# Kernel tuning notes

Measured on AMD Instinct MI355X. Metric: run time of the kernel, lower is better.

Reference implementation:

```python
"""One layer of a bidirectional hybrid encoder trunk with parallel head groups (Hymba-style).

Inputs:
  x            (BATCH, SEQ, D_MODEL)  residual stream
  norm1_g      (D_MODEL,)             pre-mixer RMSNorm gain
  w_in         (D_MODEL, IN_COLS)     single combined input projection [q | k | v | pool]
  q_norm_g     (HEAD_DIM,)            per-head RMS gain for queries (QK-norm)
  k_norm_g     (HEAD_DIM,)            per-head RMS gain for keys (QK-norm)
  sink_logits  (N_HEADS,)             learned per-head attention sink logit
  pool_w       (N_POOL_GROUPS, POOL_GROUP_W, POOL_GROUP_W)  per-group linear maps of the pooling mixer
  pool_scale   (POOL_WIDTH,)          learned per-channel scale of the pooling mixer
  w_out        (MIX_WIDTH, D_MODEL)   single output projection over concatenated head groups
  norm2_g      (D_MODEL,)             pre-FFN RMSNorm gain
  w_gate, w_up (D_MODEL, D_FF)        SwiGLU input maps
  w_down       (D_FF, D_MODEL)        SwiGLU output map
Output: (BATCH, SEQ, D_MODEL)

Mixer A: windowed (+-128) grouped-query attention with ALiBi distance penalty, QK-norm and a
per-head sink logit, evaluated over banded 128-query blocks (each block sees its own and the two
neighbouring key blocks). Mixer B: multi-scale centred mean pooling (windows 2/4/8/16, cumulative
sum form, pads excluded from the mean) minus the token, per-group linear map, per-channel scale.
"""
import math
import jax, jax.numpy as jnp
from jax import lax

D_MODEL = 4096
BATCH = 1
SEQ = 8192
DEPTH = 1

HEAD_DIM = 128
N_HEADS = D_MODEL // (2 * HEAD_DIM)
N_KV_HEADS = 4
GROUP = N_HEADS // N_KV_HEADS
ATTN_WIDTH = N_HEADS * HEAD_DIM
KV_WIDTH = N_KV_HEADS * HEAD_DIM
WINDOW = 128
BLOCK = 128
POOL_WIDTH = D_MODEL - ATTN_WIDTH
POOL_WINDOWS = (2, 4, 8, 16)
N_POOL_GROUPS = len(POOL_WINDOWS)
POOL_GROUP_W = POOL_WIDTH // N_POOL_GROUPS
MIX_WIDTH = ATTN_WIDTH + POOL_WIDTH
IN_COLS = ATTN_WIDTH + 2 * KV_WIDTH + POOL_WIDTH
D_FF = int(math.ceil(8 * D_MODEL / 3 / 256)) * 256
RMS_EPS = 1e-6
NEG_INF = -1e30


def _rmsnorm(x, g):
    xf = x.astype(jnp.float32)
    y = xf * lax.rsqrt(jnp.mean(xf * xf, axis=-1, keepdims=True) + RMS_EPS)
    return (y * g.astype(jnp.float32)).astype(x.dtype)


def _alibi_slopes(n):
    return 2.0 ** (-8.0 * jnp.arange(1, n + 1, dtype=jnp.float32) / n)


def _banded_window_attention(q, k, v, sink_logits):
    B, S, H, D = q.shape
    n = S // BLOCK
    pad = ((0, 0), (BLOCK, BLOCK), (0, 0), (0, 0))
    kp = jnp.pad(k, pad).reshape(B, n + 2, BLOCK, N_KV_HEADS, D)
    vp = jnp.pad(v, pad).reshape(B, n + 2, BLOCK, N_KV_HEADS, D)
    kb = jnp.concatenate([kp[:, :-2], kp[:, 1:-1], kp[:, 2:]], axis=2)
    vb = jnp.concatenate([vp[:, :-2], vp[:, 1:-1], vp[:, 2:]], axis=2)
    qb = q.reshape(B, n, BLOCK, N_KV_HEADS, GROUP, D)
    s = jnp.einsum('bnqkgd,bnskd->bnkgqs', qb, kb,
                   preferred_element_type=jnp.float32)
    qi = jnp.arange(BLOCK)[:, None]
    kj = jnp.arange(3 * BLOCK)[None, :]
    dist = kj - BLOCK - qi
    kpos = jnp.arange(n)[:, None] * BLOCK - BLOCK + jnp.arange(3 * BLOCK)[None, :]
    valid = (jnp.abs(dist) <= WINDOW)[None] & ((kpos >= 0) & (kpos < S))[:, None, :]
    slopes = _alibi_slopes(N_HEADS).reshape(N_KV_HEADS, GROUP, 1, 1)
    bias = -slopes * jnp.abs(dist).astype(jnp.float32)
    logits = jnp.where(valid[None, :, None, None], s + bias[None, None], NEG_INF)
    sink = sink_logits.astype(jnp.float32).reshape(1, 1, N_KV_HEADS, GROUP, 1, 1)
    lse = jnp.logaddexp(jax.nn.logsumexp(logits, axis=-1, keepdims=True), sink)
    p = jnp.exp(logits - lse)
    o = jnp.einsum('bnkgqs,bnskd->bnqkgd', p.astype(v.dtype), vb)
    return o.reshape(B, S, H * D)


def _multiscale_pool(p, pool_w, pool_scale):
    B, S, _ = p.shape
    pf = p.astype(jnp.float32).reshape(B, S, N_POOL_GROUPS, POOL_GROUP_W)
    cs = jnp.concatenate([jnp.zeros((B, 1, N_POOL_GROUPS, POOL_GROUP_W), jnp.float32),
                          jnp.cumsum(pf, axis=1)], axis=1)
    t = jnp.arange(S)
    outs = []
    for gi, w in enumerate(POOL_WINDOWS):
        left = w // 2
        right = w - 1 - left
        lo = jnp.clip(t - left, 0, S)
        hi = jnp.clip(t + right + 1, 0, S)
        seg = cs[:, :, gi]
        win_sum = jnp.take(seg, hi, axis=1) - jnp.take(seg, lo, axis=1)
        cnt = (hi - lo).astype(jnp.float32)[None, :, None]
        outs.append(win_sum / cnt - pf[:, :, gi])
    u = jnp.stack(outs, axis=2).astype(p.dtype)
    y = jnp.einsum('bsgc,gcd->bsgd', u, pool_w).reshape(B, S, POOL_WIDTH)
    return y * pool_scale


def setup_inputs(seed: int = 0) -> dict:
    key = jax.random.key(seed)
    ks = jax.random.split(key, 13)
    f32 = jnp.float32
    nrm = lambda k, shape, fan_in: jax.random.normal(k, shape, f32) * (fan_in ** -0.5)
    return {
        "x": jax.random.normal(ks[0], (BATCH, SEQ, D_MODEL), f32),
        "norm1_g": 1.0 + 0.02 * jax.random.normal(ks[1], (D_MODEL,), f32),
        "w_in": nrm(ks[2], (D_MODEL, IN_COLS), D_MODEL),
        "q_norm_g": 1.0 + 0.02 * jax.random.normal(ks[3], (HEAD_DIM,), f32),
        "k_norm_g": 1.0 + 0.02 * jax.random.normal(ks[4], (HEAD_DIM,), f32),
        "sink_logits": 0.5 * jax.random.normal(ks[5], (N_HEADS,), f32),
        "pool_w": nrm(ks[6], (N_POOL_GROUPS, POOL_GROUP_W, POOL_GROUP_W), POOL_GROUP_W),
        "pool_scale": 1.0 + 0.02 * jax.random.normal(ks[7], (POOL_WIDTH,), f32),
        "w_out": nrm(ks[8], (MIX_WIDTH, D_MODEL), MIX_WIDTH),
        "norm2_g": 1.0 + 0.02 * jax.random.normal(ks[9], (D_MODEL,), f32),
        "w_gate": nrm(ks[10], (D_MODEL, D_FF), D_MODEL),
        "w_up": nrm(ks[11], (D_MODEL, D_FF), D_MODEL),
        "w_down": nrm(ks[12], (D_FF, D_MODEL), D_FF),
    }


def reference(x, norm1_g, w_in, q_norm_g, k_norm_g, sink_logits, pool_w, pool_scale,
              w_out, norm2_g, w_gate, w_up, w_down):
    B, S, _ = x.shape
    for _layer in range(DEPTH):
        h = _rmsnorm(x, norm1_g)
        proj = h @ w_in
        q = proj[..., :ATTN_WIDTH].reshape(B, S, N_HEADS, HEAD_DIM)
        k = proj[..., ATTN_WIDTH:ATTN_WIDTH + KV_WIDTH].reshape(B, S, N_KV_HEADS, HEAD_DIM)
        v = proj[..., ATTN_WIDTH + KV_WIDTH:ATTN_WIDTH + 2 * KV_WIDTH].reshape(B, S, N_KV_HEADS, HEAD_DIM)
        p = proj[..., ATTN_WIDTH + 2 * KV_WIDTH:]
        q = _rmsnorm(q, q_norm_g) * jnp.asarray(HEAD_DIM ** -0.5, q.dtype)
        k = _rmsnorm(k, k_norm_g)
        attn_out = _banded_window_attention(q, k, v, sink_logits)
        pool_out = _multiscale_pool(p, pool_w, pool_scale)
        mixed = jnp.concatenate([attn_out, pool_out], axis=-1)
        x = x + mixed @ w_out
        h2 = _rmsnorm(x, norm2_g)
        x = x + (jax.nn.silu(h2 @ w_gate) * (h2 @ w_up)) @ w_down
    return x
```

## Files before the change

kernel.hip:

```cpp
#include <hip/hip_runtime.h>
#include <hip/hip_cooperative_groups.h>
#include <cstdio>
#include <cstdint>
namespace cg = cooperative_groups;

#define LAS __attribute__((address_space(3)))
typedef unsigned short bf16_t;
typedef short bf16x8 __attribute__((ext_vector_type(8)));
typedef float f32x4 __attribute__((ext_vector_type(4)));
typedef float f32x16 __attribute__((ext_vector_type(16)));
typedef unsigned u32x4 __attribute__((ext_vector_type(4)));
typedef unsigned u32x2 __attribute__((ext_vector_type(2)));
typedef float f32x2_t __attribute__((ext_vector_type(2)));
typedef __bf16 bf16x2_t __attribute__((ext_vector_type(2)));

constexpr int SEQ = 8192, DM = 4096, HD = 128, NH = 16, NKV = 4, INC = 5120, DFF = 11008, PW = 2048, PGW = 512;
constexpr int QOFF = 0, KOFF = 2048, VOFF = 2560, POFF = 3072;
constexpr float EPS = 1e-6f;
constexpr float LOG2E = 1.4426950408889634f;

constexpr size_t MiB = 1u << 20;
constexpr size_t WS_WIN = 0 * MiB;
constexpr size_t WS_PWT = 40 * MiB;
constexpr size_t WS_WO = 42 * MiB;
constexpr size_t WS_WGU = 74 * MiB;
constexpr size_t WS_WD = 246 * MiB;
constexpr size_t WS_XN = 332 * MiB;
constexpr size_t WS_SSQ = 396 * MiB;
constexpr size_t WS_QKVP = 398 * MiB;
constexpr size_t WS_MIX = 478 * MiB;
constexpr size_t WS_U = 542 * MiB;
constexpr size_t WS_H = 398 * MiB;
constexpr size_t WS_CTL = 574 * MiB;
constexpr size_t CTL_BYTES = 16384;
constexpr size_t WS_END = 575 * MiB;

constexpr int LDS_BYTES = 147456;
constexpr int LDS_MISC = LDS_BYTES - 64;
constexpr int NWAVES = 8;
constexpr int P1_GEMM_CUS = 216;

__device__ __forceinline__ unsigned cvtpk(float lo, float hi) { f32x2_t v = {lo, hi}; bf16x2_t b = __builtin_convertvector(v, bf16x2_t); return __builtin_bit_cast(unsigned, b); }
__device__ __forceinline__ float bflo(unsigned w) { return __uint_as_float(w << 16); }
__device__ __forceinline__ float bfhi(unsigned w) { return __uint_as_float(w & 0xffff0000u); }
__device__ __forceinline__ void st16_wt(void* p, u32x4 v) { asm volatile("global_store_dwordx4 %0, %1, off sc1\n\ts_nop 1" :: "v"(p), "v"(v) : "memory"); }

#ifndef PG8_SP2_DEFAULT
#define PG8_SP2_DEFAULT true
#endif
namespace pg8 {
constexpr int BM = 256, BK = 64, HALF = 128, HTB = HALF * BK * 2, STAGE_BYTES = 8 * HTB, NXCD = 8, WGM = 8;
__host__ __device__ __forceinline__ int lds_byte(int r, int c) { const int st = (r >> 4) * 2 + (c >> 5), rr = r & 15, cc = c & 31, ob = rr * 64 + cc * 2; return st * 1024 + (ob ^ (((ob >> 9) & 1) << 5)); }
__host__ __device__ __forceinline__ void stage_rc(int b, int& R, int& C) { const int st = b / 1024, sb = b % 1024, swz = sb ^ (((sb >> 9) & 1) << 5); R = (st >> 1) * 16 + swz / 64; C = (st & 1) * 32 + (swz % 64) / 2; }
__host__ __device__ __forceinline__ int perm32(int rho) { const int n = rho >> 4, i = rho & 15; return 8 * (i >> 2) + 4 * n + (i & 3); }

struct Unit { int pm, pn; };
struct Gemm { const bf16_t* A; const bf16_t* Bt; int lda, ldb, K; long a_grp_stride; int a_grp_shift; };

struct StaticOrder {
    int nM, nN, nwg, G, c;
    __device__ void init(int M, int N, int G_, int c_) { nM = M / BM; nN = N / BM; nwg = nM * nN; G = G_; c = c_; }
    __device__ bool next(int i, Unit& u) const {
        const long L = (long)i * G + c; if (L >= nwg) return false;
        int wgid = (int)L; { const int q = nwg / NXCD, r = nwg % NXCD, xcd = wgid % NXCD, off = wgid / NXCD; wgid = (xcd < r ? xcd * (q + 1) : r * (q + 1) + (xcd - r) * q) + off; }
        const int nig = WGM * nN, gid = wgid / nig, fm = gid * WGM, gsz = (nM - fm) < WGM ? (nM - fm) : WGM;
        u.pm = fm + ((wgid % nig) % gsz); u.pn = (wgid % nig) / gsz; return true;
    }
};


struct EpiStore {
    bf16_t* O; int ldc;
    __device__ __forceinline__ void operator()(const f32x4 (&acc)[2][2][4][2], const Unit& u, int wr, int wc, int fr, int fq) const {
        const int row0 = u.pm * BM + wr * 64 + fr, col0 = u.pn * BM + wc * 32 + 8 * fq;
#pragma unroll
        for (int ai = 0; ai < 2; ++ai)
#pragma unroll
            for (int m = 0; m < 4; ++m) { bf16_t* rowp = O + (size_t)(row0 + ai * HALF + m * 16) * ldc + col0;
#pragma unroll
                for (int bj = 0; bj < 2; ++bj) { const f32x4 v0 = acc[ai][bj][m][0], v1 = acc[ai][bj][m][1];
                    u32x4 w; w.x = cvtpk(v0[0], v0[1]); w.y = cvtpk(v0[2], v0[3]); w.z = cvtpk(v1[0], v1[1]); w.w = cvtpk(v1[2], v1[3]);
                    *(u32x4*)(rowp + bj * HALF) = w; } }
    }
};
struct EpiPool {
    bf16_t* O; int ldc; int coloff; const float* scale;
    __device__ __forceinline__ void operator()(const f32x4 (&acc)[2][2][4][2], const Unit& u, int wr, int wc, int fr, int fq) const {
        const int row0 = u.pm * BM + wr * 64 + fr, col0 = u.pn * BM + wc * 32 + 8 * fq;
        f32x4 sv[2][2];
#pragma unroll
        for (int bj = 0; bj < 2; ++bj)
#pragma unroll
            for (int n = 0; n < 2; ++n) sv[bj][n] = *(const f32x4*)(scale + col0 + bj * HALF + 4 * n);
#pragma unroll
        for (int ai = 0; ai < 2; ++ai)
#pragma unroll
            for (int m = 0; m < 4; ++m) { bf16_t* rowp = O + (size_t)(row0 + ai * HALF + m * 16) * ldc + coloff + col0;
#pragma unroll
                for (int bj = 0; bj < 2; ++bj) { const f32x4 v0 = acc[ai][bj][m][0] * sv[bj][0], v1 = acc[ai][bj][m][1] * sv[bj][1];
                    u32x4 w; w.x = cvtpk(v0[0], v0[1]); w.y = cvtpk(v0[2], v0[3]); w.z = cvtpk(v1[0], v1[1]); w.w = cvtpk(v1[2], v1[3]);
                    *(u32x4*)(rowp + bj * HALF) = w; } }
    }
};
struct EpiWout {
    const float* X; bf16_t* xb; float* ssq;
    __device__ __forceinline__ void operator()(const f32x4 (&acc)[2][2][4][2], const Unit& u, int wr, int wc, int fr, int fq) const {
        const int row0 = u.pm * BM + wr * 64 + fr, col0 = u.pn * BM + wc * 32 + 8 * fq;
#pragma unroll
        for (int ai = 0; ai < 2; ++ai)
#pragma unroll
            for (int m = 0; m < 4; ++m) { const int row = row0 + ai * HALF + m * 16; const size_t off = (size_t)row * DM + col0; float s = 0.f;
#pragma unroll
                for (int bj = 0; bj < 2; ++bj) {
                    const f32x4 x0 = __builtin_nontemporal_load((const f32x4*)(X + off + bj * HALF)), x1 = __builtin_nontemporal_load((const f32x4*)(X + off + bj * HALF + 4));
                    const f32x4 v0 = acc[ai][bj][m][0] + x0, v1 = acc[ai][bj][m][1] + x1;
                    u32x4 w; w.x = cvtpk(v0[0], v0[1]); w.y = cvtpk(v0[2], v0[3]); w.z = cvtpk(v1[0], v1[1]); w.w = cvtpk(v1[2], v1[3]);
                    *(u32x4*)(xb + off + bj * HALF) = w;
                    s += (v0[0] * v0[0] + v0[1] * v0[1]) + (v0[2] * v0[2] + v0[3] * v0[3]) + (v1[0] * v1[0] + v1[1] * v1[1]) + (v1[2] * v1[2] + v1[3] * v1[3]); }
                s += __shfl_xor(s, 16); s += __shfl_xor(s, 32);
                if (fq == 0) ssq[(size_t)row * 64 + u.pn * 4 + wc] = s; }
    }
};
struct EpiGateUp {
    bf16_t* H; const float* ssq; const LAS float* rstd_lds; int pm_cached;
    __device__ __forceinline__ void operator()(const f32x4 (&acc)[2][2][4][2], const Unit& u, int wr, int wc, int fr, int fq) const {
        const int row0 = u.pm * BM + wr * 64 + fr, col0 = u.pn * HALF + wc * 32 + 8 * fq;
        const bool cached = (u.pm == pm_cached);
#pragma unroll
        for (int ai = 0; ai < 2; ++ai)
#pragma unroll
            for (int m = 0; m < 4; ++m) { const int row = row0 + ai * HALF + m * 16;
                float rstd;
                if (cached) rstd = rstd_lds[row - u.pm * BM];
                else {
                    const f32x4* sp = (const f32x4*)(ssq + (size_t)row * 64 + fq * 16);
                    const f32x4 a = sp[0], b = sp[1], c = sp[2], d = sp[3];
                    float s = ((a[0] + a[1]) + (a[2] + a[3])) + ((b[0] + b[1]) + (b[2] + b[3])) + ((c[0] + c[1]) + (c[2] + c[3])) + ((d[0] + d[1]) + (d[2] + d[3]));
                    s += __shfl_xor(s, 16); s += __shfl_xor(s, 32);
                    rstd = __builtin_amdgcn_rsqf(s * (1.0f / DM) + EPS);
                }
                float hv[8];
#pragma unroll
                for (int n = 0; n < 2; ++n)
#pragma unroll
                    for (int i = 0; i < 4; ++i) { const float g = acc[ai][0][m][n][i] * rstd, up = acc[ai][1][m][n][i] * rstd;
                        hv[4 * n + i] = g * __builtin_amdgcn_rcpf(1.0f + __expf(-g)) * up; }
                u32x4 w; w.x = cvtpk(hv[0], hv[1]); w.y = cvtpk(hv[2], hv[3]); w.z = cvtpk(hv[4], hv[5]); w.w = cvtpk(hv[6], hv[7]);
                *(u32x4*)(H + (size_t)row * DFF + col0) = w; }
    }
};
struct EpiDown {
    float* out; const bf16_t* xb;
    __device__ __forceinline__ void operator()(const f32x4 (&acc)[2][2][4][2], const Unit& u, int wr, int wc, int fr, int fq) const {
        const int row0 = u.pm * BM + wr * 64 + fr, col0 = u.pn * BM + wc * 32 + 8 * fq;
#pragma unroll
        for (int ai = 0; ai < 2; ++ai)
#pragma unroll
            for (int m = 0; m < 4; ++m) { const size_t off = (size_t)(row0 + ai * HALF + m * 16) * DM + col0;
#pragma unroll
                for (int bj = 0; bj < 2; ++bj) {
                    const u32x4 xw = *(const u32x4*)(xb + off + bj * HALF);
                    const f32x4 x0 = (f32x4){bflo(xw.x), bfhi(xw.x), bflo(xw.y), bfhi(xw.y)}, x1 = (f32x4){bflo(xw.z), bfhi(xw.z), bflo(xw.w), bfhi(xw.w)};
                    __builtin_nontemporal_store(acc[ai][bj][m][0] + x0, (f32x4*)(out + off + bj * HALF)); __builtin_nontemporal_store(acc[ai][bj][m][1] + x1, (f32x4*)(out + off + bj * HALF + 4)); } }
    }
};

template <class Epi, bool ALIGN_EPI, bool SP2 = PG8_SP2_DEFAULT>
__device__ __forceinline__ void gemm_phase(LAS unsigned char* lds, const Gemm g, const StaticOrder& S, const Epi& E) {
    int tid = threadIdx.x; asm volatile("" : "+v"(tid));
    const int wid = __builtin_amdgcn_readfirstlane(tid >> 6), lane = tid & 63, wr = wid >> 2, wc = wid & 3, fr = lane & 15, fq = lane >> 4;
    const int K = g.K, nt = K / BK;
    unsigned voffA[2], voffB[2];
#pragma unroll
    for (int i = 0; i < 2; ++i) { int R, C; stage_rc(tid * 16 + i * 8192, R, C); const int Rb = (R & ~31) + perm32(R & 31);
        voffA[i] = (unsigned)(R * g.lda + C) * 2u; voffB[i] = (unsigned)(Rb * g.ldb + C) * 2u; }
    const size_t kstep = (size_t)(BK * 2);
    const size_t hstepA = (size_t)HALF * g.lda * 2, hstepB = (size_t)HALF * g.ldb * 2;
    const size_t tstepA = 2 * hstepA, tstepB = 2 * hstepB;
    const unsigned ldsw = (unsigned)wid * 1024u;
    const int aoff = lds_byte(wr * 64 + fr, fq * 8), boff = lds_byte(wc * 32 + fr, fq * 8);
#define PG8_SA(b, h) (((b) * 2 + (h)) * HTB)
#define PG8_SB(b, h) ((4 + (b) * 2 + (h)) * HTB)
#define PG8_STAGE(bufoff, gbase, voff) do { _Pragma("unroll") for (int _i = 0; _i < 2; ++_i) \
        __builtin_amdgcn_global_load_lds((const unsigned*)((const char*)(gbase) + (voff)[_i]), (LAS unsigned*)(lds + (bufoff) + ldsw + _i * 8192), 16, 0, 0); } while (0)
#define PG8_LDA(dst, b, h) do { _Pragma("unroll") for (int m = 0; m < 4; ++m) _Pragma("unroll") for (int k = 0; k < 2; ++k) dst[m][k] = *(const LAS bf16x8*)(lds + PG8_SA(b, h) + aoff + m * 2048 + k * 1024); } while (0)
#define PG8_LDB(dst, b, h) do { _Pragma("unroll") for (int n = 0; n < 2; ++n) _Pragma("unroll") for (int k = 0; k < 2; ++k) dst[n][k] = *(const LAS bf16x8*)(lds + PG8_SB(b, h) + boff + n * 2048 + k * 1024); } while (0)
#define PG8_MMA(ai, bj, At, Bt) do { __builtin_amdgcn_s_setprio(1); _Pragma("unroll") for (int m = 0; m < 4; ++m) _Pragma("unroll") for (int n = 0; n < 2; ++n) _Pragma("unroll") for (int k = 0; k < 2; ++k) \
        acc[ai][bj][m][n] = __builtin_amdgcn_mfma_f32_16x16x32_bf16(Bt[n][k], At[m][k], acc[ai][bj][m][n], 0, 0, 0); __builtin_amdgcn_s_setprio(0); } while (0)
#define PG8_WAIT_V(n) asm volatile("s_waitcnt vmcnt(" #n ")" ::: "memory")
#define PG8_WAIT_L(n) asm volatile("s_waitcnt lgkmcnt(" #n ")" ::: "memory")
#define PG8_BAR __builtin_amdgcn_s_barrier()
#define PG8_SCHED __builtin_amdgcn_sched_barrier(0)
#define PG8_ABASE(u) ((const char*)g.A + ((size_t)((u).pn >> g.a_grp_shift) * (size_t)g.a_grp_stride) * 2 + (size_t)(u).pm * tstepA)
    Unit cur, nxt; int ui = 0;
    if (!S.next(0, cur)) return;
    f32x4 acc[2][2][4][2];
#pragma unroll
    for (int a = 0; a < 2; ++a)
// ... 166 lines not shown

__device__ __forceinline__ unsigned attn_vload(u32x4 (&vw)[4], const bf16_t* __restrict__ QKVP, int nb, int kh, int vb, int tid) {
    const int kp = tid & 63, cgp = tid >> 6; const int kpos = (nb - 1) * 128 + vb * 128 + 2 * kp;
    const bool okv = (kpos >= 0) && (kpos < SEQ);
    const bf16_t* vp = QKVP + (size_t)(okv ? kpos : 0) * INC + VOFF + kh * HD + cgp * 16;
    vw[0] = *(const u32x4*)(vp); vw[1] = *(const u32x4*)(vp + INC); vw[2] = *(const u32x4*)(vp + 8); vw[3] = *(const u32x4*)(vp + INC + 8);
    return okv ? 0xffffffffu : 0u;
}
__device__ __forceinline__ void attn_vwrite(LAS unsigned char* Vt, const u32x4 (&vwr)[4], unsigned vmask, int tid) {
    const int kp = tid & 63, cgp = tid >> 6;
    LAS unsigned* vp = (LAS unsigned*)(Vt + (16 * cgp) * VROWB + kp * 4);
#pragma unroll
    for (int cc = 0; cc < 2; ++cc) { const u32x4 a = vwr[2 * cc] & vmask, b = vwr[2 * cc + 1] & vmask; LAS unsigned* q = vp + cc * 8 * (VROWB / 4);
        q[0 * (VROWB / 4)] = (a.x & 0xffffu) | (b.x << 16); q[1 * (VROWB / 4)] = (a.x >> 16) | (b.x & 0xffff0000u);
        q[2 * (VROWB / 4)] = (a.y & 0xffffu) | (b.y << 16); q[3 * (VROWB / 4)] = (a.y >> 16) | (b.y & 0xffff0000u);
        q[4 * (VROWB / 4)] = (a.z & 0xffffu) | (b.z << 16); q[5 * (VROWB / 4)] = (a.z >> 16) | (b.z & 0xffff0000u);
        q[6 * (VROWB / 4)] = (a.w & 0xffffu) | (b.w << 16); q[7 * (VROWB / 4)] = (a.w >> 16) | (b.w & 0xffff0000u); }
}
__device__ __forceinline__ void attn_qload(u32x4 (&qw)[8], const bf16_t* __restrict__ QKVP, int nb, int hq, int r0, int lane) {
    const bf16_t* qp = QKVP + (size_t)(nb * 128 + r0 + (lane & 31)) * INC + QOFF + hq * HD + 8 * (lane >> 5);
#pragma unroll
    for (int d0 = 0; d0 < 8; ++d0) qw[d0] = *(const u32x4*)(qp + 16 * d0);
}

__device__ __forceinline__ void attn_unit(LAS unsigned char* lds, const bf16_t* __restrict__ QKVP, bf16_t* __restrict__ MIX,
                                          const float* __restrict__ gq, const float* __restrict__ gk, const float* __restrict__ sinkl, int nb, int kh) {
    int tid = threadIdx.x; asm volatile("" : "+v"(tid));
    const int wid = __builtin_amdgcn_readfirstlane(tid >> 6);
    LAS unsigned char* Ks = lds; LAS unsigned char* Vt = lds + 384 * KROWB;
    const int hq = kh * 4 + (wid >> 1);
    u32x4 qw[8]; attn_qload(qw, QKVP, nb, hq, (wid & 1) * 64, tid & 63);
    {
        const int c = tid & 15, rr = tid >> 4;
        const f32x4 g0 = *(const f32x4*)(gk + c * 8), g1 = *(const f32x4*)(gk + c * 8 + 4);
        u32x4 kw[12];
#pragma unroll
        for (int pass = 0; pass < 12; ++pass) { const int kpos = (nb - 1) * 128 + pass * 32 + rr; const bool ok = (kpos >= 0 && kpos < SEQ);
            kw[pass] = *(const u32x4*)(QKVP + (size_t)(ok ? kpos : 0) * INC + KOFF + kh * HD + c * 8); }
#pragma unroll
        for (int pass = 0; pass < 12; ++pass) {
            const int j = pass * 32 + rr; const int kpos = (nb - 1) * 128 + j; const u32x4 w = kw[pass] & ((kpos >= 0 && kpos < SEQ) ? 0xffffffffu : 0u);
            const f32x4 a = (f32x4){bflo(w.x), bfhi(w.x), bflo(w.y), bfhi(w.y)}, b = (f32x4){bflo(w.z), bfhi(w.z), bflo(w.w), bfhi(w.w)};
            float ss = (a[0] * a[0] + a[1] * a[1]) + (a[2] * a[2] + a[3] * a[3]) + (b[0] * b[0] + b[1] * b[1]) + (b[2] * b[2] + b[3] * b[3]);
            ss += __shfl_xor(ss, 1); ss += __shfl_xor(ss, 2); ss += __shfl_xor(ss, 4); ss += __shfl_xor(ss, 8);
            const float rs = __builtin_amdgcn_rsqf(ss * (1.0f / HD) + EPS);
            const f32x4 oa = a * rs * g0, ob = b * rs * g1;
            u32x4 o; o.x = cvtpk(oa[0], oa[1]); o.y = cvtpk(oa[2], oa[3]); o.z = cvtpk(ob[0], ob[1]); o.w = cvtpk(ob[2], ob[3]);
            *(LAS u32x4*)(Ks + j * KROWB + c * 16) = o;
        }
    }
    u32x4 vw[4]; unsigned vmask = attn_vload(vw, QKVP, nb, kh, 0, tid);
    __syncthreads();
    const float slope2 = exp2f(-0.5f * (float)(hq + 1)) * LOG2E;
    const float sink2 = sinkl[hq] * LOG2E;
    float bnd;
    { const int l_ = tid & 63; const float a_ = fmaxf(fabsf(gq[l_]), fabsf(gq[l_ + 64])), b_ = fmaxf(fabsf(gk[l_]), fabsf(gk[l_ + 64]));
      bnd = wave_max(a_) * wave_max(b_) * (11.313708499f * LOG2E * 1.01f); }
    const bool use_bound = __builtin_amdgcn_readfirstlane(bnd < 45.0f ? 1 : 0) != 0;
#pragma unroll 1
    for (int qt = 0; qt < 2; ++qt) {
        int lane = tid & 63; asm volatile("" : "+v"(lane));
        const int r = lane & 31, h = lane >> 5;
        const int r0 = (wid & 1) * 64 + qt * 32;
        bf16x8 qf[8];
        {
            float ss = 0.f;
#pragma unroll
            for (int d0 = 0; d0 < 8; ++d0) {
                const float e0 = bflo(qw[d0].x), e1 = bfhi(qw[d0].x), e2 = bflo(qw[d0].y), e3 = bfhi(qw[d0].y), e4 = bflo(qw[d0].z), e5 = bfhi(qw[d0].z), e6 = bflo(qw[d0].w), e7 = bfhi(qw[d0].w);
                ss += (e0 * e0 + e1 * e1) + (e2 * e2 + e3 * e3) + (e4 * e4 + e5 * e5) + (e6 * e6 + e7 * e7); }
            ss += __shfl_xor(ss, 32);
            const float qs = __builtin_amdgcn_rsqf(ss * (1.0f / HD) + EPS) * (0.08838834764831845f * LOG2E);
#pragma unroll
            for (int d0 = 0; d0 < 8; ++d0) { const f32x4 ga = *(const f32x4*)(gq + 16 * d0 + 8 * h), gb = *(const f32x4*)(gq + 16 * d0 + 8 * h + 4);
                u32x4 o; o.x = cvtpk(bflo(qw[d0].x) * qs * ga[0], bfhi(qw[d0].x) * qs * ga[1]); o.y = cvtpk(bflo(qw[d0].y) * qs * ga[2], bfhi(qw[d0].y) * qs * ga[3]);
                o.z = cvtpk(bflo(qw[d0].z) * qs * gb[0], bfhi(qw[d0].z) * qs * gb[1]); o.w = cvtpk(bflo(qw[d0].w) * qs * gb[2], bfhi(qw[d0].w) * qs * gb[3]);
                qf[d0] = __builtin_bit_cast(bf16x8, o); }
        }
        const int hr = 4 * h - r;
        const int kt_first = (nb == 0) ? ((128 - r0 + 31) / 32 < 0 ? 0 : (128 - r0) / 32) : 0;
        const int kt_last = (nb == SEQ / 128 - 1) ? ((256 - r0) / 32 > 9 ? 9 : (256 - r0) / 32) : 9;
#define ATT_SCORES(kt_, sub_) \
        bf16x8 kf_[8]; { const LAS unsigned char* kp_ = Ks + (r0 + 32 * (kt_) + r) * KROWB + h * 16; \
            _Pragma("unroll") for (int d0 = 0; d0 < 8; ++d0) kf_[d0] = *(const LAS bf16x8*)(kp_ + d0 * 32); } \
        __builtin_amdgcn_sched_barrier(0);        \
        f32x16 s_; { const int dk_ = hr + 32 * (kt_) - 128; \
            _Pragma("unroll") for (int reg = 0; reg < 16; ++reg) s_[reg] = -slope2 * fabsf((float)(dk_ + crow(reg, 0))) - (sub_); \
            if ((kt_) == 0) { _Pragma("unroll") for (int reg = 0; reg < 16; ++reg) s_[reg] = (hr + crow(reg, 0) >= 0) ? s_[reg] : -1e30f; } \
            if ((kt_) == 8) { _Pragma("unroll") for (int reg = 0; reg < 16; ++reg) s_[reg] = (hr + crow(reg, 0) <= 0) ? s_[reg] : -1e30f; } \
            _Pragma("unroll") for (int d0 = 0; d0 < 8; ++d0) s_ = __builtin_amdgcn_mfma_f32_32x32x16_bf16(kf_[d0], qf[d0], s_, 0, 0, 0); }
        float mx = fmaxf(bnd, sink2);
        if (!use_bound) {
            mx = -1e30f;
#pragma unroll 1
            for (int kt = kt_first; kt < kt_last; ++kt) {
                ATT_SCORES(kt, 0.f)
#pragma unroll
                for (int reg = 0; reg < 16; ++reg) mx = fmaxf(mx, s_[reg]);
            }
            mx = fmaxf(mx, __shfl_xor(mx, 32)); mx = fmaxf(mx, sink2);
        }
        f32x16 o0 = {}, o1 = {}, o2 = {}, o3 = {}; float lsum = 0.f;
#pragma unroll 1
        for (int vb = 0; vb < 3; ++vb) {
            __syncthreads();
            attn_vwrite(Vt, vw, vmask, tid);
            { const int nvb = (vb == 2) ? 0 : vb + 1; if (!(qt == 1 && vb == 2)) vmask = attn_vload(vw, QKVP, nb, kh, nvb, tid); }
            __syncthreads();
            int kt_lo = (128 * vb - r0) / 32; if (kt_lo < kt_first) kt_lo = kt_first;
            int kt_hi = (128 * vb + 128 - r0) / 32; if (kt_hi > kt_last) kt_hi = kt_last;
#pragma unroll 1
            for (int kt = kt_lo; kt < kt_hi; ++kt) {
                ATT_SCORES(kt, mx)
                const int jl = r0 + 32 * kt - 128 * vb;
                u32x2 vfa[2][4], vfb[2][4];
#pragma unroll
                for (int st = 0; st < 2; ++st) { const LAS unsigned char* vbase = Vt + r * VROWB + (jl + 16 * st + 4 * h) * 2;
#pragma unroll
                    for (int dblk = 0; dblk < 4; ++dblk) { vfa[st][dblk] = *(const LAS u32x2*)(vbase + dblk * 32 * VROWB); vfb[st][dblk] = *(const LAS u32x2*)(vbase + dblk * 32 * VROWB + 16); } }
                __builtin_amdgcn_sched_barrier(0);
                float ps = 0.f;
#pragma unroll
                for (int reg = 0; reg < 16; ++reg) { s_[reg] = __builtin_amdgcn_exp2f(s_[reg]); ps += s_[reg]; }
                lsum += ps;
#pragma unroll
                for (int st = 0; st < 2; ++st) {
                    u32x4 pw; pw.x = cvtpk(s_[8 * st + 0], s_[8 * st + 1]); pw.y = cvtpk(s_[8 * st + 2], s_[8 * st + 3]); pw.z = cvtpk(s_[8 * st + 4], s_[8 * st + 5]); pw.w = cvtpk(s_[8 * st + 6], s_[8 * st + 7]);
                    const bf16x8 pa = __builtin_bit_cast(bf16x8, pw);
#define ATT_PV(ox, dblk) { const u32x4 vv_ = (u32x4){vfa[st][dblk].x, vfa[st][dblk].y, vfb[st][dblk].x, vfb[st][dblk].y}; ox = __builtin_amdgcn_mfma_f32_32x32x16_bf16(__builtin_bit_cast(bf16x8, vv_), pa, ox, 0, 0, 0); }
                    ATT_PV(o0, 0) ATT_PV(o1, 1) ATT_PV(o2, 2) ATT_PV(o3, 3)
#undef ATT_PV
                }
            }
        }
#undef ATT_SCORES
        if (qt == 0) attn_qload(qw, QKVP, nb, hq, r0 + 32, lane);
        lsum += __shfl_xor(lsum, 32);
        lsum += __builtin_amdgcn_exp2f(sink2 - mx);
        const float li = 1.0f / lsum;
        bf16_t* op = MIX + (size_t)(nb * 128 + r0 + r) * DM + hq * HD + 8 * h;
#define ATT_ST(ox, dblk) { _Pragma("unroll") for (int gp = 0; gp < 2; ++gp) { \
            const unsigned x0_ = cvtpk(ox[8 * gp + 0] * li, ox[8 * gp + 1] * li), x1_ = cvtpk(ox[8 * gp + 2] * li, ox[8 * gp + 3] * li); \
            const unsigned y0_ = cvtpk(ox[8 * gp + 4] * li, ox[8 * gp + 5] * li), y1_ = cvtpk(ox[8 * gp + 6] * li, ox[8 * gp + 7] * li); \
            const auto s0_ = __builtin_amdgcn_permlane32_swap(x0_, y0_, false, false); const auto s1_ = __builtin_amdgcn_permlane32_swap(x1_, y1_, false, false); \
            *(u32x4*)(op + (dblk) * 32 + gp * 16) = (u32x4){(unsigned)s0_[0], (unsigned)s1_[0], (unsigned)s0_[1], (unsigned)s1_[1]}; } }
        ATT_ST(o0, 0) ATT_ST(o1, 1) ATT_ST(o2, 2) ATT_ST(o3, 3)
#undef ATT_ST
    }
    __syncthreads();
}

__device__ __forceinline__ f32x4 bf4lo(const u32x4 w) { return (f32x4){bflo(w.x), bfhi(w.x), bflo(w.y), bfhi(w.y)}; }
__device__ __forceinline__ f32x4 bf4hi(const u32x4 w) { return (f32x4){bflo(w.z), bfhi(w.z), bflo(w.w), bfhi(w.w)}; }
__device__ __forceinline__ void pool_rows(const bf16_t* __restrict__ pb, bf16_t* __restrict__ ub, int grp, int blk0, int bstride, unsigned* cnt) {
    const int L = 1 << grp, W = 2 << grp; const int nsteps = (16 + W - 1 + 3) & ~3;
    for (int blk = blk0; blk < SEQ / 16; blk += bstride) {
        const int t0 = blk * 16;
        f32x4 a0 = {0.f, 0.f, 0.f, 0.f}, a1 = {0.f, 0.f, 0.f, 0.f};
#pragma unroll 4
        for (int k = 0; k < nsteps; ++k) {
            const int ta = t0 - L + k, ts = ta - W, t = ta - L + 1;
            const bool oka = (ta >= 0) && (ta < SEQ), oks = (ts >= t0 - L) && (ts >= 0) && (ts < SEQ), oko = (t >= t0) && (t < t0 + 16);
            const u32x4 wa = *(const u32x4*)(pb + (size_t)(oka ? ta : t0) * INC), wsb = *(const u32x4*)(pb + (size_t)(oks ? ts : t0) * INC), wc = *(const u32x4*)(pb + (size_t)(oko ? t : t0) * INC);
            const float ma = oka ? 1.f : 0.f, ms = oks ? 1.f : 0.f;
            a0 += bf4lo(wa) * ma - bf4lo(wsb) * ms; a1 += bf4hi(wa) * ma - bf4hi(wsb) * ms;
            if (oko) {
                const int lo = (t - L) < 0 ? 0 : (t - L), hi = (t + L) > SEQ ? SEQ : (t + L);
                const float ic = 1.0f / (float)(hi - lo);
                const f32x4 u0 = a0 * ic - bf4lo(wc), u1 = a1 * ic - bf4hi(wc);
                u32x4 o; o.x = cvtpk(u0[0], u0[1]); o.y = cvtpk(u0[2], u0[3]); o.z = cvtpk(u1[0], u1[1]); o.w = cvtpk(u1[2], u1[3]);
                if (cnt) st16_wt(ub + (size_t)t * PGW, o); else *(u32x4*)(ub + (size_t)t * PGW) = o;
            }
        }
        if (cnt) {
            asm volatile("s_waitcnt vmcnt(0)" ::: "memory");
            if ((threadIdx.x & 63) == 0) (void)__hip_atomic_fetch_add(cnt + (t0 >> 8) * 4 + grp, 1u, __ATOMIC_RELAXED, __HIP_MEMORY_SCOPE_AGENT);
        }
    }
}

#define XB_TMO      128
#define XB_XCNT(j)  (256  + 64 * (j))
#define XB_XSUB(j)  (1280 + 64 * (j))
#define XB_XGEN(j)  (2304 + 64 * (j))
#define XB_TOP      3328
#define XB_TOPGEN   3392
#define XCD_BAR_WORDS 3456
#define XB_SPIN_CAP (1u << 18)
__device__ __forceinline__ unsigned xb_ld(unsigned* p)              { return __hip_atomic_load(p, __ATOMIC_RELAXED, __HIP_MEMORY_SCOPE_AGENT); }
__device__ __forceinline__ unsigned xb_add(unsigned* p, unsigned v) { return __hip_atomic_fetch_add(p, v, __ATOMIC_RELAXED, __HIP_MEMORY_SCOPE_AGENT); }
__device__ __forceinline__ unsigned xb_xcc_id() { return (unsigned)__builtin_amdgcn_s_getreg((3 << 11) | 20) & 0xFu; }
#define XB_SPIN(cond, bar) do { unsigned _sp = 0; while (cond) { __builtin_amdgcn_s_sleep(1); \
    if ((++_sp & 255u) == 0u) { if (xb_ld(&(bar)[XB_TMO])) break; if (_sp > XB_SPIN_CAP) { atomicAdd(&(bar)[XB_TMO], 1u); break; } } } } while (0)
struct XcdBarrier { unsigned* bar; unsigned x; volatile LAS unsigned* st; };
__device__ __forceinline__ XcdBarrier xcd_barrier_post(unsigned* bar, volatile LAS unsigned* st) {
    XcdBarrier b; b.bar = bar; b.x = xb_xcc_id(); b.st = st;
    if (threadIdx.x == 0) (void)xb_add(&bar[XB_XCNT(b.x)], 1u);
    return b;
}
__device__ __forceinline__ void xcd_barrier_complete(unsigned* bar, unsigned x, unsigned& nloc, unsigned& nx) {
    const unsigned G = gridDim.x * gridDim.y * gridDim.z;
    unsigned sum, cnt, mine, sp = 0u;
    for (;;) {
        sum = 0u; cnt = 0u; mine = 0u;
#pragma unroll
        for (unsigned j = 0; j < 16; ++j) { const unsigned c = xb_ld(&bar[XB_XCNT(j)]); sum += c; cnt += (c > 0u) ? 1u : 0u; mine = (j == x) ? c : mine; }
        if (sum == G) break;
        __builtin_amdgcn_s_sleep(1);
        if ((++sp & 255u) == 0u) { if (xb_ld(&bar[XB_TMO])) break; if (sp > XB_SPIN_CAP) { atomicAdd(&bar[XB_TMO], 1u); break; } }
    }
    nloc = mine > 0u ? mine : 1u; nx = cnt > 0u ? cnt : 1u;
}
__device__ __forceinline__ void xcd_barrier(const XcdBarrier& b) {
    asm volatile("s_waitcnt vmcnt(0)" ::: "memory");
    __syncthreads();
    if (threadIdx.x == 0) {
        unsigned* bar = b.bar;
        __builtin_amdgcn_s_waitcnt(0);
        unsigned nloc = b.st[0], nx = b.st[1];
        if (nloc == 0u) { xcd_barrier_complete(bar, b.x, nloc, nx); b.st[0] = nloc; b.st[1] = nx; }
        const unsigned old = xb_add(&bar[XB_XSUB(b.x)], 1u);
        const unsigned gen = old / nloc;
        if (old + 1u == (gen + 1u) * nloc) {
            __builtin_amdgcn_fence(__ATOMIC_RELEASE, "agent");
            asm volatile("s_waitcnt vmcnt(0)" ::: "memory");
            const unsigned og = xb_add(&bar[XB_TOP], 1u);
            const unsigned tg = og / nx;
            if (og + 1u == (tg + 1u) * nx) xb_add(&bar[XB_TOPGEN], 1u);
            else XB_SPIN(xb_ld(&bar[XB_TOPGEN]) == tg, bar);
            __builtin_amdgcn_fence(__ATOMIC_ACQUIRE, "agent");
            xb_add(&bar[XB_XGEN(b.x)], 1u);
            asm volatile("s_waitcnt vmcnt(0)" ::: "memory");
        } else {
            XB_SPIN(xb_ld(&bar[XB_XGEN(b.x)]) == gen, bar);
            __builtin_amdgcn_fence(__ATOMIC_ACQUIRE, "agent");
            asm volatile("s_waitcnt vmcnt(0)" ::: "memory");
        }
    }
    __syncthreads();
}

__global__ void __launch_bounds__(NWAVES * 64, 2) fwd_kernel(Args args) {
    extern __shared__ __attribute__((aligned(16))) unsigned char lds_raw[];
    LAS unsigned char* lds = (LAS unsigned char*)lds_raw;
    cg::grid_group grid = cg::this_grid();
    const int tid = threadIdx.x, lane = tid & 63, wave = __builtin_amdgcn_readfirstlane(tid >> 6);
    const int G = gridDim.x, bid = blockIdx.x;
    const int gw = bid * NWAVES + wave, NGW = G * NWAVES;
    const bool split_roles = (G == 256);
    unsigned char* ws = args.ws;
    volatile LAS unsigned* bst = (volatile LAS unsigned*)(lds + LDS_MISC);
    if (tid == 0) { bst[0] = 0u; bst[1] = 0u; }
    __syncthreads();
    const XcdBarrier xbar = xcd_barrier_post((unsigned*)(ws + WS_CTL), bst);
    const float* x = args.in[0]; const float* norm1_g = args.in[1]; const float* w_in = args.in[2]; const float* q_norm_g = args.in[3]; const float* k_norm_g = args.in[4];
    const float* sink_logits = args.in[5]; const float* pool_w = args.in[6]; const float* pool_scale = args.in[7]; const float* w_out = args.in[8]; const float* norm2_g = args.in[9];
    const float* w_gate = args.in[10]; const float* w_up = args.in[11]; const float* w_down = args.in[12];
    float* out = args.out;
    bf16_t* WinT = (bf16_t*)(ws + WS_WIN); bf16_t* PwT = (bf16_t*)(ws + WS_PWT); bf16_t* WoT = (bf16_t*)(ws + WS_WO); bf16_t* WguT = (bf16_t*)(ws + WS_WGU); bf16_t* WdT = (bf16_t*)(ws + WS_WD);
    bf16_t* XN = (bf16_t*)(ws + WS_XN); float* SSQ = (float*)(ws + WS_SSQ); bf16_t* QKVP = (bf16_t*)(ws + WS_QKVP); bf16_t* MIX = (bf16_t*)(ws + WS_MIX); bf16_t* U = (bf16_t*)(ws + WS_U); bf16_t* Hb = (bf16_t*)(ws + WS_H);

    {
        cvt_range(args, 0, split_roles ? CVT_SPLIT : CI_TOTAL, gw, NGW, (LAS unsigned*)(lds + wave * 16384), lane);
        for (int m = gw; m < SEQ; m += NGW) {
            const f32x4* xr = (const f32x4*)(x + (size_t)m * DM) + lane; const f32x4* gr = (const f32x4*)norm1_g + lane;
            f32x4 v[16]; float s = 0.f;
#pragma unroll
            for (int j = 0; j < 16; ++j) { v[j] = __builtin_nontemporal_load(xr + 64 * j); s += (v[j][0] * v[j][0] + v[j][1] * v[j][1]) + (v[j][2] * v[j][2] + v[j][3] * v[j][3]); }
            const float rstd = __builtin_amdgcn_rsqf(wave_sum(s) * (1.0f / DM) + EPS);
            u32x2* o8 = (u32x2*)(XN + (size_t)m * DM) + lane;
#pragma unroll
            for (int j = 0; j < 16; ++j) { const f32x4 gg = gr[64 * j]; const f32x4 y = v[j] * rstd * gg; u32x2 w; w.x = cvtpk(y[0], y[1]); w.y = cvtpk(y[2], y[3]); o8[64 * j] = w; }
        }
    }
    if (ws == nullptr) grid.sync();
    xcd_barrier(xbar);

    {
        if (!split_roles || bid < P1_GEMM_CUS) {
            pg8::Gemm g{XN, WinT, DM, DM, DM, 0, 0}; pg8::StaticOrder S; S.init(SEQ, INC, split_roles ? P1_GEMM_CUS : G, bid);
            pg8::EpiStore E{QKVP, INC};
            pg8::gemm_phase<pg8::EpiStore, true>(lds, g, S, E);
        } else {
            cvt_range(args, CVT_SPLIT, CI_TOTAL - CI_D, (bid - P1_GEMM_CUS) * NWAVES + wave, (G - P1_GEMM_CUS) * NWAVES, (LAS unsigned*)(lds + wave * 16384), lane);
        }
    }
    xcd_barrier(xbar);

    if (G == 256) {
        unsigned* pcnt = (unsigned*)(ws + WS_CTL + 14400);
        {
            const int grp = gw & 3; const bf16_t* pb = QKVP + POFF + grp * PGW + lane * 8; bf16_t* ub = U + (size_t)grp * SEQ * PGW + lane * 8;
            pool_rows(pb, ub, grp, gw >> 2, NGW >> 2, pcnt);
        }
        {
            pg8::Gemm g{U, PwT, PGW, PGW, PGW, (long)SEQ * PGW, 1}; pg8::StaticOrder S; S.init(SEQ, PW, G, bid);
            pg8::Unit u0;
            if (S.next(0, u0) && wave == 0) {
                unsigned* c = pcnt + u0.pm * 4 + (u0.pn >> 1); unsigned spins = 0;
                while ((unsigned)__builtin_amdgcn_readfirstlane(__hip_atomic_load(c, __ATOMIC_RELAXED, __HIP_MEMORY_SCOPE_AGENT)) < 16u) { __builtin_amdgcn_s_sleep(2); if (++spins > (1u << 22)) break; }
                __builtin_amdgcn_fence(__ATOMIC_ACQUIRE, "agent");
                asm volatile("s_waitcnt vmcnt(0)" ::: "memory");
            }
            __syncthreads();
            pg8::EpiPool E{MIX, DM, PW, pool_scale};
            pg8::gemm_phase<pg8::EpiPool, true>(lds, g, S, E);
        }
        for (int un = bid; un < (SEQ / 128) * NKV; un += G) attn_unit(lds, QKVP, MIX, q_norm_g, k_norm_g, sink_logits, un >> 2, un & 3);
    } else {
        for (int un = bid; un < (SEQ / 128) * NKV; un += G) attn_unit(lds, QKVP, MIX, q_norm_g, k_norm_g, sink_logits, un >> 2, un & 3);
        {
            const int grp = gw & 3; const bf16_t* pb = QKVP + POFF + grp * PGW + lane * 8; bf16_t* ub = U + (size_t)grp * SEQ * PGW + lane * 8;
            pool_rows(pb, ub, grp, gw >> 2, NGW >> 2, nullptr);
        }
        xcd_barrier(xbar);
        pg8::Gemm g{U, PwT, PGW, PGW, PGW, (long)SEQ * PGW, 1}; pg8::StaticOrder S; S.init(SEQ, PW, G, bid);
        pg8::EpiPool E{MIX, DM, PW, pool_scale};
        pg8::gemm_phase<pg8::EpiPool, true>(lds, g, S, E);
    }
    xcd_barrier(xbar);

    {
        pg8::Gemm g{MIX, WoT, DM, DM, DM, 0, 0}; pg8::StaticOrder S; S.init(SEQ, DM, G, bid);
        pg8::EpiWout E{x, XN, SSQ};
        pg8::gemm_phase<pg8::EpiWout, true>(lds, g, S, E);
    }
    xcd_barrier(xbar);

    {
        pg8::Gemm g{XN, WguT, DM, DM, DM, 0, 0}; pg8::StaticOrder S; S.init(SEQ, 2 * DFF, G, bid);
        LAS float* rstd_lds = (LAS float*)(lds + pg8::STAGE_BYTES);
        int pm_cached = -1;
        { pg8::Unit u0; if (S.next(0, u0)) { pm_cached = u0.pm;
            const int rowl = tid >> 1, hf = tid & 1; const f32x4* sp = (const f32x4*)(SSQ + (size_t)(pm_cached * 256 + rowl) * 64 + hf * 32);
            float sacc = 0.f;
#pragma unroll
            for (int q = 0; q < 8; ++q) { const f32x4 v = sp[q]; sacc += (v[0] + v[1]) + (v[2] + v[3]); }
            sacc += __shfl_xor(sacc, 1);
            if (hf == 0) rstd_lds[rowl] = __builtin_amdgcn_rsqf(sacc * (1.0f / DM) + EPS); } }
        __syncthreads();
        pg8::EpiGateUp E{Hb, SSQ, rstd_lds, pm_cached};
        pg8::gemm_phase<pg8::EpiGateUp, true>(lds, g, S, E);
        {
            const int nunits = (SEQ / 256) * (2 * DFF / 256), nfull = nunits % G;
            if (!split_roles) {}
            else if (nfull != 0 && bid >= nfull) cvt_range(args, CI_TOTAL - CI_D, CI_TOTAL, (bid - nfull) * NWAVES + wave, (G - nfull) * NWAVES, (LAS unsigned*)(lds + wave * 16384), lane);
            else if (nfull == 0) cvt_range(args, CI_TOTAL - CI_D, CI_TOTAL, gw, NGW, (LAS unsigned*)(lds + wave * 16384), lane);
        }
    }
    xcd_barrier(xbar);

    {
        pg8::Gemm g{Hb, WdT, DFF, DFF, DFF, 0, 0}; pg8::StaticOrder S; S.init(SEQ, DM, G, bid);
        pg8::EpiDown E{out, XN};
        pg8::gemm_phase<pg8::EpiDown, true>(lds, g, S, E);
    }
}

extern "C" void kernel_launch(void* const* d_in, const int* in_sizes, int n_in, void* d_out, int out_size, void* d_ws, size_t ws_size, hipStream_t stream) {
    static int grid = 0;
    if (grid == 0) {
        if (n_in != 13 || out_size != SEQ * DM || ws_size < WS_END) { fprintf(stderr, "kernel_launch: unexpected shapes (n_in %d out %d ws %zu)\n", n_in, out_size, ws_size); grid = -1; return; }
        int dev = 0, cus = 0, per_cu = 0;
        if (hipGetDevice(&dev) != hipSuccess || hipDeviceGetAttribute(&cus, hipDeviceAttributeMultiprocessorCount, dev) != hipSuccess) { grid = -1; return; }
        if (hipFuncSetAttribute((const void*)fwd_kernel, hipFuncAttributeMaxDynamicSharedMemorySize, LDS_BYTES) != hipSuccess) { fprintf(stderr, "kernel_launch: hipFuncSetAttribute failed\n"); grid = -1; return; }
        if (hipOccupancyMaxActiveBlocksPerMultiprocessor(&per_cu, (const void*)fwd_kernel, NWAVES * 64, LDS_BYTES) != hipSuccess || per_cu < 1) { fprintf(stderr, "kernel_launch: occupancy query gave %d\n", per_cu); per_cu = 1; }
        (void)hipGetLastError();
        grid = cus * 1;
    }
    if (grid < 0) return;
    Args a{};
    for (int i = 0; i < 13; ++i) a.in[i] = (const float*)d_in[i];
    a.out = (float*)d_out; a.ws = (unsigned char*)d_ws;
    if (hipMemsetAsync((char*)d_ws + WS_CTL, 0, CTL_BYTES, stream) != hipSuccess) { fprintf(stderr, "kernel_launch: memset of the barrier words failed\n"); return; }
    void* kargs[] = {&a};
    hipError_t e = hipLaunchCooperativeKernel((const void*)fwd_kernel, dim3(grid), dim3(NWAVES * 64), kargs, LDS_BYTES, stream);
    if (e != hipSuccess) fprintf(stderr, "kernel_launch: cooperative launch failed: %s (grid %d)\n", hipGetErrorString(e), grid);
}
```

Baseline: 2.348 ms.

## Replace pool-to-GEMM counter handoff with barrier and remap attention units

Removes the fine-grained per-tile counter signalling (write-through stores, atomic increments, spin-wait) between the pooling stage and the pooling GEMM on the 256-block path. All block counts now run attention, then pooling, then a device barrier, then the pooling GEMM. When the grid has 256 blocks, attention units are also remapped so that consecutive block ids cover different KV heads and two halves of the sequence. This simplifies synchronisation and may improve cache locality for attention, but gives up the overlap between the pooling GEMM and the tail of the pooling stage.

```diff
diff --git a/kernel.hip b/kernel.hip
--- a/kernel.hip
+++ b/kernel.hip
@@ -43,7 +43,6 @@
 __device__ __forceinline__ unsigned cvtpk(float lo, float hi) { f32x2_t v = {lo, hi}; bf16x2_t b = __builtin_convertvector(v, bf16x2_t); return __builtin_bit_cast(unsigned, b); }
 __device__ __forceinline__ float bflo(unsigned w) { return __uint_as_float(w << 16); }
 __device__ __forceinline__ float bfhi(unsigned w) { return __uint_as_float(w & 0xffff0000u); }
-__device__ __forceinline__ void st16_wt(void* p, u32x4 v) { asm volatile("global_store_dwordx4 %0, %1, off sc1\n\ts_nop 1" :: "v"(p), "v"(v) : "memory"); }
 
 #ifndef PG8_SP2_DEFAULT
 #define PG8_SP2_DEFAULT true
@@ -516,7 +515,7 @@
 
 __device__ __forceinline__ f32x4 bf4lo(const u32x4 w) { return (f32x4){bflo(w.x), bfhi(w.x), bflo(w.y), bfhi(w.y)}; }
 __device__ __forceinline__ f32x4 bf4hi(const u32x4 w) { return (f32x4){bflo(w.z), bfhi(w.z), bflo(w.w), bfhi(w.w)}; }
-__device__ __forceinline__ void pool_rows(const bf16_t* __restrict__ pb, bf16_t* __restrict__ ub, int grp, int blk0, int bstride, unsigned* cnt) {
+__device__ __forceinline__ void pool_rows(const bf16_t* __restrict__ pb, bf16_t* __restrict__ ub, int grp, int blk0, int bstride) {
     const int L = 1 << grp, W = 2 << grp; const int nsteps = (16 + W - 1 + 3) & ~3;
     for (int blk = blk0; blk < SEQ / 16; blk += bstride) {
         const int t0 = blk * 16;
@@ -533,12 +532,8 @@
                 const float ic = 1.0f / (float)(hi - lo);
                 const f32x4 u0 = a0 * ic - bf4lo(wc), u1 = a1 * ic - bf4hi(wc);
                 u32x4 o; o.x = cvtpk(u0[0], u0[1]); o.y = cvtpk(u0[2], u0[3]); o.z = cvtpk(u1[0], u1[1]); o.w = cvtpk(u1[2], u1[3]);
-                if (cnt) st16_wt(ub + (size_t)t * PGW, o); else *(u32x4*)(ub + (size_t)t * PGW) = o;
+                *(u32x4*)(ub + (size_t)t * PGW) = o;
             }
-        }
-        if (cnt) {
-            asm volatile("s_waitcnt vmcnt(0)" ::: "memory");
-            if ((threadIdx.x & 63) == 0) (void)__hip_atomic_fetch_add(cnt + (t0 >> 8) * 4 + grp, 1u, __ATOMIC_RELAXED, __HIP_MEMORY_SCOPE_AGENT);
         }
     }
 }
@@ -651,33 +646,20 @@
     }
     xcd_barrier(xbar);
 
-    if (G == 256) {
-        unsigned* pcnt = (unsigned*)(ws + WS_CTL + 14400);
+    {
+        for (int un = bid; un < (SEQ / 128) * NKV; un += G) {
+            int nbq = un >> 2, khq = un & 3;
+            if (G == 256) { const int x = un & 7, l = un >> 3; khq = x & 3; nbq = (x >> 2) * 32 + l; }
+            attn_unit(lds, QKVP, MIX, q_norm_g, k_norm_g, sink_logits, nbq, khq);
+        }
         {
             const int grp = gw & 3; const bf16_t* pb = QKVP + POFF + grp * PGW + lane * 8; bf16_t* ub = U + (size_t)grp * SEQ * PGW + lane * 8;
-            pool_rows(pb, ub, grp, gw >> 2, NGW >> 2, pcnt);
-        }
-        {
-            pg8::Gemm g{U, PwT, PGW, PGW, PGW, (long)SEQ * PGW, 1}; pg8::StaticOrder S; S.init(SEQ, PW, G, bid);
-            pg8::Unit u0;
-            if (S.next(0, u0) && wave == 0) {
-                unsigned* c = pcnt + u0.pm * 4 + (u0.pn >> 1); unsigned spins = 0;
-                while ((unsigned)__builtin_amdgcn_readfirstlane(__hip_atomic_load(c, __ATOMIC_RELAXED, __HIP_MEMORY_SCOPE_AGENT)) < 16u) { __builtin_amdgcn_s_sleep(2); if (++spins > (1u << 22)) break; }
-                __builtin_amdgcn_fence(__ATOMIC_ACQUIRE, "agent");
-                asm volatile("s_waitcnt vmcnt(0)" ::: "memory");
-            }
-            __syncthreads();
-            pg8::EpiPool E{MIX, DM, PW, pool_scale};
-            pg8::gemm_phase<pg8::EpiPool, true>(lds, g, S, E);
-        }
-        for (int un = bid; un < (SEQ / 128) * NKV; un += G) attn_unit(lds, QKVP, MIX, q_norm_g, k_norm_g, sink_logits, un >> 2, un & 3);
-    } else {
-        for (int un = bid; un < (SEQ / 128) * NKV; un += G) attn_unit(lds, QKVP, MIX, q_norm_g, k_norm_g, sink_logits, un >> 2, un & 3);
-        {
-            const int grp = gw & 3; const bf16_t* pb = QKVP + POFF + grp * PGW + lane * 8; bf16_t* ub = U + (size_t)grp * SEQ * PGW + lane * 8;
-            pool_rows(pb, ub, grp, gw >> 2, NGW >> 2, nullptr);
-        }
-        xcd_barrier(xbar);
+            pool_rows(pb, ub, grp, gw >> 2, NGW >> 2);
+        }
+    }
+    xcd_barrier(xbar);
+
+    {
         pg8::Gemm g{U, PwT, PGW, PGW, PGW, (long)SEQ * PGW, 1}; pg8::StaticOrder S; S.init(SEQ, PW, G, bid);
         pg8::EpiPool E{MIX, DM, PW, pool_scale};
         pg8::gemm_phase<pg8::EpiPool, true>(lds, g, S, E);
```

Result: no change. 2.332 ms, median of 2 (-0.7%).
